# Optimization experiments

Measured on AMD Instinct MI355X. Metric: run time of the kernel, lower is better.

The kernel has to match this reference:

```python
import math
import jax, jax.numpy as jnp
from jax import lax
import numpy as np

D_MODEL = 2048
BATCH = 2
SEQ = 8192
DEPTH = 2

D_FF = 5632
NORM_EPS = 1e-6

W_LRU = 1024
LRU_HEADS = 8
LRU_BLOCK = W_LRU // LRU_HEADS
CONV_W = 4
CONV_PAD_L = 2
LRU_C = 8.0

W_MLSTM = 1024
MLSTM_HEADS = 4
MLSTM_DH = W_MLSTM // MLSTM_HEADS
MLSTM_CHUNK = 64

AB_SPLITS = (W_LRU, W_LRU, W_MLSTM, W_MLSTM, W_MLSTM, W_MLSTM, 4 * MLSTM_HEADS)
AB_IN = 2 * W_LRU + 4 * W_MLSTM + 4 * MLSTM_HEADS

GLA_HEADS = 4
GLA_DK = 128
GLA_DV = 256
GLA_QK = GLA_HEADS * GLA_DK
GLA_V = GLA_HEADS * GLA_DV
GLA_RANK = 16
GLA_TAU = 16.0
GLA_CHUNK = 64

S5_W = 1024
S5_GROUP = 16
S5_GROUPS = S5_W // S5_GROUP
S5_P = 64
S5_DT_MIN = 0.001
S5_DT_MAX = 0.1

CD_SPLITS = (GLA_QK, GLA_QK, GLA_V, GLA_V, 2 * GLA_RANK, S5_W)
CD_IN = 2 * GLA_QK + 2 * GLA_V + 2 * GLA_RANK + S5_W

MIX_OUT = W_LRU + W_MLSTM


def _split(t, sizes):
    bounds = [int(b) for b in np.cumsum(sizes)[:-1]]
    return jnp.split(t, bounds, axis=-1)


def rms_norm(x, g):
    xf = x.astype(jnp.float32)
    y = xf * lax.rsqrt(jnp.mean(xf * xf, axis=-1, keepdims=True) + NORM_EPS)
    return (y * g.astype(jnp.float32)).astype(x.dtype)


def headwise_rms_norm(t, g):
    y = t * lax.rsqrt(jnp.mean(t * t, axis=-1, keepdims=True) + NORM_EPS)
    return y.reshape(t.shape[:2] + (-1,)) * g


def swiglu(h, w_gu, w_down):
    g, u = jnp.split(h @ w_gu, 2, axis=-1)
    return (jax.nn.silu(g) * u) @ w_down


def _heads(t, n):
    return t.reshape(t.shape[:2] + (n, -1)).transpose(0, 2, 1, 3)


def _flip_seq(t):
    return jnp.flip(t, axis=2)


def _to_chunks(t, chunk):
    b, h, s = t.shape[:3]
    t = t.reshape((b, h, s // chunk, chunk) + t.shape[3:])
    return jnp.moveaxis(t, 2, 0)


def _from_chunks(t):
    nc, b, h, l = t.shape[:4]
    return jnp.moveaxis(t, 0, 2).reshape((b, h, nc * l) + t.shape[4:])


def _affine_combine(e1, e2):
    a1, b1 = e1
    a2, b2 = e2
    return a1 * a2, a2 * b1 + b2


def _complex_affine_combine(e1, e2):
    a1r, a1i, b1r, b1i = e1
    a2r, a2i, b2r, b2i = e2
    ar = a1r * a2r - a1i * a2i
    ai = a1r * a2i + a1i * a2r
    br = a2r * b1r - a2i * b1i + b2r
    bi = a2r * b1i + a2i * b1r + b2i
    return ar, ai, br, bi


def centred_depthwise_conv(x, w, b):
    c = x.shape[-1]
    y = lax.conv_general_dilated(
        x, w[:, None, :].astype(x.dtype), window_strides=(1,),
        padding=[(CONV_PAD_L, CONV_W - 1 - CONV_PAD_L)],
        dimension_numbers=('NWC', 'WIO', 'NWC'), feature_group_count=c)
    return y + b


def block_diag_linear(x, w, b):
    xh = x.reshape(x.shape[:2] + (LRU_HEADS, LRU_BLOCK))
    return jnp.einsum('bshi,hij->bshj', xh, w).reshape(x.shape) + b


def rg_lru_direction(x, w_r, b_r, w_i, b_i, lam, reverse):
    r = jax.nn.sigmoid(block_diag_linear(x, w_r, b_r))
    i = jax.nn.sigmoid(block_diag_linear(x, w_i, b_i))
    log_a = -LRU_C * r * jax.nn.softplus(-lam)
    a = jnp.exp(log_a)
    b = jnp.sqrt(-jnp.expm1(2.0 * log_a)) * (i * x)
    _, h = lax.associative_scan(_affine_combine, (a, b), axis=1, reverse=reverse)
    return h


def mlstm_chunkwise(q, k, v, ig, lf):
    bsz, nh, _, dh = q.shape
    L = MLSTM_CHUNK
    mask = jnp.tril(jnp.ones((L, L), dtype=bool))
    xs = tuple(_to_chunks(t, L) for t in (q, k, v, ig, lf))

    def step(carry, inp):
        c_st, n_st, m_st = carry
        qt, kt, vt, it, ft = inp
        cum = jnp.cumsum(ft, axis=-1)
        dmat = jnp.where(mask, cum[..., :, None] - cum[..., None, :] + it[..., None, :], -jnp.inf)
        m_inter = cum + m_st[..., None]
        m_t = jnp.maximum(jnp.max(dmat, axis=-1), m_inter)
        w_intra = jnp.exp(dmat - m_t[..., None])
        w_inter = jnp.exp(m_inter - m_t)
        s = jnp.einsum('bhtd,bhsd->bhts', qt, kt) * w_intra
        num = jnp.einsum('bhts,bhse->bhte', s, vt) + w_inter[..., None] * jnp.einsum('bhtd,bhde->bhte', qt, c_st)
        den = jnp.sum(s, axis=-1) + w_inter * jnp.einsum('bhtd,bhd->bht', qt, n_st)
        h = num / jnp.maximum(jnp.abs(den), jnp.exp(-m_t))[..., None]
        tot = cum[..., -1]
        dec_s = tot[..., None] - cum + it
        m_new = jnp.maximum(tot + m_st, jnp.max(dec_s, axis=-1))
        ws = jnp.exp(dec_s - m_new[..., None])
        wc = jnp.exp(tot + m_st - m_new)
        c_new = wc[..., None, None] * c_st + jnp.einsum('bhs,bhsd,bhse->bhde', ws, kt, vt)
        n_new = wc[..., None] * n_st + jnp.einsum('bhs,bhsd->bhd', ws, kt)
        return (c_new, n_new, m_new), h

    init = (jnp.zeros((bsz, nh, dh, dh), q.dtype), jnp.zeros((bsz, nh, dh), q.dtype),
            jnp.zeros((bsz, nh), q.dtype))
    _, hs = lax.scan(step, init, xs)
    return _from_chunks(hs)


def mixer_ab(h, w_in, conv_w, conv_b, lru_gate_w, lru_gate_b, lru_lambda, mlstm_gate_b, mlstm_norm, w_out):
    bsz, s, _ = h.shape
    proj = (h @ w_in).astype(jnp.float32)
    xr, gr, q, k, v, o, gates = _split(proj, AB_SPLITS)
    xr = centred_depthwise_conv(xr, conv_w, conv_b)
    h_lru = (rg_lru_direction(xr, lru_gate_w[0, 0], lru_gate_b[0, 0], lru_gate_w[0, 1], lru_gate_b[0, 1],
                              lru_lambda[0], False)
             + rg_lru_direction(xr, lru_gate_w[1, 0], lru_gate_b[1, 0], lru_gate_w[1, 1], lru_gate_b[1, 1],
                                lru_lambda[1], True))
    y_a = jax.nn.gelu(gr) * h_lru
    q = _heads(q, MLSTM_HEADS) * (MLSTM_DH ** -0.5)
    k = _heads(k, MLSTM_HEADS)
    v = _heads(v, MLSTM_HEADS)
    g = (gates.reshape(bsz, s, 2, 2, MLSTM_HEADS) + mlstm_gate_b).transpose(2, 3, 0, 4, 1)
    h_f = mlstm_chunkwise(q, k, v, g[0, 0], jax.nn.log_sigmoid(g[0, 1]))
    h_b = _flip_seq(mlstm_chunkwise(_flip_seq(q), _flip_seq(k), _flip_seq(v), _flip_seq(g[1, 0]),
                                    _flip_seq(jax.nn.log_sigmoid(g[1, 1]))))
    hm = headwise_rms_norm((h_f + h_b).transpose(0, 2, 1, 3), mlstm_norm)
    y_b = jax.nn.sigmoid(o) * hm
    y = jnp.concatenate([y_a, y_b], axis=-1)
    return y.astype(h.dtype) @ w_out


def gla_chunked(q, k, v, la):
    bsz, nh, _, dk = q.shape
    dv = v.shape[-1]
    L = GLA_CHUNK
    mask = jnp.tril(jnp.ones((L, L), dtype=bool))[..., None]
    xs = tuple(_to_chunks(t, L) for t in (q, k, v, la))

    def step(s_st, inp):
        qt, kt, vt, at = inp
        cum = jnp.cumsum(at, axis=2)
        rel = jnp.where(mask, cum[:, :, :, None, :] - cum[:, :, None, :, :], -jnp.inf)
        attn = jnp.einsum('bhtd,bhsd,bhtsd->bhts', qt, kt, jnp.exp(rel))
        o = jnp.einsum('bhts,bhse->bhte', attn, vt) + jnp.einsum('bhtd,bhde->bhte', qt * jnp.exp(cum), s_st)
        tot = cum[:, :, -1]
        s_new = jnp.exp(tot)[..., None] * s_st + jnp.einsum('bhsd,bhse->bhde', kt * jnp.exp(tot[:, :, None] - cum), vt)
        return s_new, o

    _, os_ = lax.scan(step, jnp.zeros((bsz, nh, dk, dv), q.dtype), xs)
    return _from_chunks(os_)


def s5_discretise(a_re, a_im, log_dt, b_re, b_im):
    dt = jnp.exp(log_dt)[:, None]
    mag = jnp.exp(dt * a_re)
    lr = mag * jnp.cos(dt * a_im)
    li = mag * jnp.sin(dt * a_im)
    den = a_re * a_re + a_im * a_im
    nr = lr - 1.0
    cr = (nr * a_re + li * a_im) / den
    ci = (li * a_re - nr * a_im) / den
    bbr = cr[..., None] * b_re - ci[..., None] * b_im
    bbi = cr[..., None] * b_im + ci[..., None] * b_re
    return lr, li, bbr, bbi


def s5_scan(ug, lr, li, bbr, bbi, reverse):
    bu_r = jnp.einsum('bsgc,gpc->bsgp', ug, bbr)
    bu_i = jnp.einsum('bsgc,gpc->bsgp', ug, bbi)
    ar = jnp.broadcast_to(lr, bu_r.shape)
    ai = jnp.broadcast_to(li, bu_r.shape)
    _, _, xr, xi = lax.associative_scan(_complex_affine_combine, (ar, ai, bu_r, bu_i), axis=1, reverse=reverse)
    return xr, xi


def s5_mixer(u, a_re, a_im, log_dt, b_re, b_im, c_re, c_im, d, w_glu):
    bsz, s, _ = u.shape
    ug = u.reshape(bsz, s, S5_GROUPS, S5_GROUP)
    fr, fi = s5_scan(ug, *s5_discretise(a_re[0], a_im[0], log_dt[0], b_re, b_im), False)
    br_, bi_ = s5_scan(ug, *s5_discretise(a_re[1], a_im[1], log_dt[1], b_re, b_im), True)
    xr = fr + br_
    xi = fi + bi_
    y = (jnp.einsum('bsgp,gcp->bsgc', xr, c_re) - jnp.einsum('bsgp,gcp->bsgc', xi, c_im)
         + d.reshape(S5_GROUPS, S5_GROUP) * ug)
    y = jax.nn.gelu(y.reshape(bsz, s, S5_W))
    return y * jax.nn.sigmoid(y @ w_glu)


def mixer_cd(h, w_in, gla_w_gate2, gla_gate_b, gla_norm, s5_a_re, s5_a_im, s5_log_dt,
             s5_b_re, s5_b_im, s5_c_re, s5_c_im, s5_d, s5_w_glu, w_out):
    bsz, s, _ = h.shape
    proj = (h @ w_in).astype(jnp.float32)
    q, k, v, r, glr, u = _split(proj, CD_SPLITS)
    q = _heads(q, GLA_HEADS) * (GLA_DK ** -0.5)
    k = _heads(k, GLA_HEADS)
    v = _heads(v, GLA_HEADS)
    low = glr.reshape(bsz, s, 2, GLA_RANK)
    gate_pre = jnp.einsum('bsdr,drk->dbsk', low, gla_w_gate2) + gla_gate_b[:, None, None, :]
    la = (jax.nn.log_sigmoid(gate_pre) / GLA_TAU).reshape(2, bsz, s, GLA_HEADS, GLA_DK).transpose(0, 1, 3, 2, 4)
    o_f = gla_chunked(q, k, v, la[0])
    o_b = _flip_seq(gla_chunked(_flip_seq(q), _flip_seq(k), _flip_seq(v), _flip_seq(la[1])))
    y_c = headwise_rms_norm((o_f + o_b).transpose(0, 2, 1, 3), gla_norm) * jax.nn.silu(r)
    y_d = s5_mixer(u, s5_a_re, s5_a_im, s5_log_dt, s5_b_re, s5_b_im, s5_c_re, s5_c_im, s5_d, s5_w_glu)
    y = jnp.concatenate([y_c, y_d], axis=-1)
    return y.astype(h.dtype) @ w_out

# ... rest of the reference not shown
```

## Files before the change

### kernel.hip

```cpp
#define DBG_SKIP 0
#define DBG_DUP 0
#define DBG_XSYNC 0
#include <hip/hip_runtime.h>
#include <hip/hip_cooperative_groups.h>
#include <cstdio>
#include <cstdint>
namespace cg = cooperative_groups;
namespace pg8 {
#define PG8_LAS __attribute__((address_space(3)))
typedef unsigned short bf16_t;
typedef short bf16x8 __attribute__((ext_vector_type(8)));
typedef float f32x4 __attribute__((ext_vector_type(4)));
typedef unsigned u32x4 __attribute__((ext_vector_type(4)));
constexpr int BM = 256, BK = 64, HALF = 128, HTB = HALF * BK * 2  , STAGE_BYTES = 8 * HTB, NXCD = 8, WGM = 8;

__host__ __device__ __forceinline__ int lds_byte(int r, int c) { const int st = (r >> 4) * 2 + (c >> 5), rr = r & 15, cc = c & 31, ob = rr * 64 + cc * 2; return st * 1024 + (ob ^ (((ob >> 9) & 1) << 5)); }
__host__ __device__ __forceinline__ void stage_rc(int b, int& R, int& C) { const int st = b / 1024, sb = b % 1024, swz = sb ^ (((sb >> 9) & 1) << 5); R = (st >> 1) * 16 + swz / 64; C = (st & 1) * 32 + (swz % 64) / 2; }
__host__ __device__ __forceinline__ int perm32(int rho) { const int n = rho >> 4, i = rho & 15; return 8 * (i >> 2) + 4 * n + (i & 3); }

struct Unit { int pm, pn; };
struct Gemm { const bf16_t* A; const bf16_t* Bt; int M, N, K; };

struct StaticOrder {
    int nM, nN, nwg, G, c;
// ... 468 lines not shown
#pragma unroll
            for (int k = 0; k < 4; ++k) { const bf16x8 av = *(const LAS bf16x8*)(XC + (16 * rt + (lane & 15)) * 136 + k * 32 + (lane >> 4) * 8);
#pragma unroll
                for (int g = 0; g < 4; ++g) acc[g] = mfma16(av, bfr[g][k], acc[g]); }
#pragma unroll
            for (int j = 0; j < 4; ++j) { const int t = 16 * rt + (lane >> 4) * 4 + j; const float xv = XF[t * 132 + j0 + (lane & 15)];
#pragma unroll
                for (int dir = 0; dir < 2; ++dir) { const float r = sigm(acc[dir * 2][j] + gb[dir * 2]), ii = sigm(acc[dir * 2 + 1][j] + gb[dir * 2 + 1]);
                    const float la = -8.0f * r * sp[dir]; const float x2 = 2.0f * la;
                    const float om = x2 > -0.3f ? -x2 * (1.0f + x2 * (0.5f + x2 * (0.16666667f + x2 * (0.041666668f + x2 * 0.008333334f)))) : 1.0f - __expf(x2);
                    const float bv = __builtin_amdgcn_sqrtf(om) * ii * xv; const unsigned o = (unsigned)dir * (unsigned)(T * 1024) + (unsigned)t * 1024u;
                    lap[o] = f2bf(la); bvp[o] = f2bf(bv); } }
        }
        __syncthreads();
    }
}
constexpr int LSEG = 128, LNSEG = SEQ / LSEG;
DI void lru_pass1(const Ctx& C, const bf16* LA, const bf16* BV, f32x2* AGG) {
    const int gt = (C.gw / NWAVES) * NTHR + C.tid, ngt = (C.ngw / NWAVES) * NTHR;
    for (int idx = gt; idx < BATCH * 2 * LNSEG * 512; idx += ngt) {
        const int ch = (idx & 511) * 2, sl = (idx >> 9) & (LNSEG - 1), dir = (idx >> 15) & 1, b = idx >> 16;
        float A0 = 1.f, H0 = 0.f, A1 = 1.f, H1 = 0.f;
        const size_t base = ((size_t)dir * T + (size_t)b * SEQ) * 1024 + ch;
#pragma unroll 16
        for (int i = 0; i < LSEG; ++i) { const int li = sl * LSEG + i, t = dir ? SEQ - 1 - li : li; const unsigned o = (unsigned)t * 1024u;
            const unsigned lw = *(const unsigned*)(LA + base + o), bw = *(const unsigned*)(BV + base + o);
            const float a0 = __expf(bflo(lw)), a1 = __expf(bfhi(lw)); A0 *= a0; H0 = a0 * H0 + bflo(bw); A1 *= a1; H1 = a1 * H1 + bfhi(bw); }
        *(f32x4*)(AGG + ((size_t)((b * 2 + dir) * LNSEG + sl)) * 1024 + ch) = (f32x4){A0, H0, A1, H1};
    }
}
DI void lru_pass3(const Ctx& C, const bf16* LA, const bf16* BV, const f32x2* AGG, const bf16* PROJ, float* HT, bf16* YMIX) {
    const int gt = (C.gw / NWAVES) * NTHR + C.tid, ngt = (C.ngw / NWAVES) * NTHR;
    for (int idx = gt; idx < BATCH * LNSEG * 512; idx += ngt) {
        const int ch = (idx & 511) * 2, seg = (idx >> 9) & (LNSEG - 1), b = idx >> 15;
        float h0 = 0.f, h1 = 0.f;
#pragma unroll 8
        for (int s = 0; s < seg; ++s) { const f32x4 e = *(const f32x4*)(AGG + ((size_t)((b * 2 + 0) * LNSEG + s)) * 1024 + ch); h0 = e.x * h0 + e.y; h1 = e.z * h1 + e.w; }
        const size_t tok0 = (size_t)b * SEQ + seg * LSEG; const bf16* la0 = LA + tok0 * 1024 + ch; const bf16* bv0 = BV + tok0 * 1024 + ch; bf16* yp = YMIX + tok0 * D + ch;
#pragma unroll 16
        for (int i = 0; i < LSEG; ++i) { const unsigned lw = *(const unsigned*)(la0 + i * 1024), bw = *(const unsigned*)(bv0 + i * 1024);
            h0 = __expf(bflo(lw)) * h0 + bflo(bw); h1 = __expf(bfhi(lw)) * h1 + bfhi(bw); *(unsigned*)(yp + i * D) = pk2(h0, h1); }
        h0 = 0.f; h1 = 0.f;
#pragma unroll 8
        for (int s = 0; s < LNSEG - 1 - seg; ++s) { const f32x4 e = *(const f32x4*)(AGG + ((size_t)((b * 2 + 1) * LNSEG + s)) * 1024 + ch); h0 = e.x * h0 + e.y; h1 = e.z * h1 + e.w; }
        const bf16* la1 = la0 + (size_t)T * 1024; const bf16* bv1 = bv0 + (size_t)T * 1024; const bf16* gp = PROJ + tok0 * AB_N + 1024 + ch;
#pragma unroll 16
        for (int i = LSEG - 1; i >= 0; --i) { const unsigned lw = *(const unsigned*)(la1 + i * 1024), bw = *(const unsigned*)(bv1 + i * 1024), gw = *(const unsigned*)(gp + (size_t)i * AB_N), fw = *(const unsigned*)(yp + i * D);
            h0 = __expf(bflo(lw)) * h0 + bflo(bw); h1 = __expf(bfhi(lw)) * h1 + bfhi(bw);
            *(unsigned*)(yp + i * D) = pk2(gelu_tanh(bflo(gw)) * (bflo(fw) + h0), gelu_tanh(bfhi(gw)) * (bfhi(fw) + h1)); }
    }
}

template <int ACT  > DI void hnorm_phase(const Ctx& C, const bf16* HF, const bf16* HB, const float* g, const bf16* gate, int ldg, bf16* Y  ) {
    for (int it0 = 2 * C.gw; it0 < T * 4; it0 += 2 * C.ngw) {
        v2u a[2], b[2], gt[2]; f32x4 gv[2]; size_t o[2]; int hh[2], tk[2];
#pragma unroll
        for (int u = 0; u < 2; ++u) { const int it = it0 + u; tk[u] = it >> 2; hh[u] = it & 3; o[u] = (size_t)tk[u] * 1024 + hh[u] * 256 + 4 * C.lane;
            a[u] = *(const v2u*)(HF + o[u]); b[u] = *(const v2u*)(HB + o[u]); gv[u] = *(const f32x4*)(g + hh[u] * 256 + 4 * C.lane); gt[u] = *(const v2u*)(gate + (size_t)tk[u] * ldg + hh[u] * 256 + 4 * C.lane); }
#pragma unroll
        for (int u = 0; u < 2; ++u) {
            float v[4] = {bflo(a[u].x) + bflo(b[u].x), bfhi(a[u].x) + bfhi(b[u].x), bflo(a[u].y) + bflo(b[u].y), bfhi(a[u].y) + bfhi(b[u].y)};
            const float rstd = 1.0f / sqrtf(wave_sum((v[0] * v[0] + v[1] * v[1]) + (v[2] * v[2] + v[3] * v[3])) * (1.0f / 256.0f) + EPS);
            float z[4] = {bflo(gt[u].x), bfhi(gt[u].x), bflo(gt[u].y), bfhi(gt[u].y)}, r[4];
#pragma unroll
            for (int i = 0; i < 4; ++i) { const float s = sigm(z[i]); r[i] = v[i] * rstd * gv[u][i] * (ACT == 0 ? s : z[i] * s); }
            v2u w; w.x = pk2(r[0], r[1]); w.y = pk2(r[2], r[3]); *(v2u*)(Y + (size_t)tk[u] * D + hh[u] * 256 + 4 * C.lane) = w; }
    }
}

#define TOKOF(c, l) ((size_t)b * SEQ + (size_t)(dir ? SEQ - 1 - ((c) * 64 + (l)) : ((c) * 64 + (l))))
DI float wave_incl_add(float v, int lane) {
#pragma unroll
    for (int o = 1; o < 64; o <<= 1) { const float t = __shfl_up(v, o); if (lane >= o) v += t; }
    return v;
}
DI float wave_incl_max(float v, int lane) {
#pragma unroll
    for (int o = 1; o < 64; o <<= 1) { const float t = __shfl_up(v, o); if (lane >= o) v = fmaxf(v, t); }
    return v;
}
#define LBAR() do { asm volatile("s_waitcnt lgkmcnt(0)" ::: "memory"); __builtin_amdgcn_s_barrier(); asm volatile("" ::: "memory"); } while (0)
DI void mlstm_pre(const Ctx& C, const bf16* PROJ, const float* GATES, f32x4* TAB, bf16* PP) {
    constexpr int LQ = 264, LT = 72;
    LAS bf16* Qs = (LAS bf16*)(C.lds); LAS bf16* Ks = (LAS bf16*)(C.lds + 33792); LAS float* sg = (LAS float*)(C.lds + 67584); LAS float* spm = sg + 64; LAS bf16* Ps = (LAS bf16*)(C.lds + 68096);
    const int tid = C.tid, lane = C.lane, w = C.wave; const float scale = 0.0625f;
    v4u qreg[4], kreg[4];
#define PRE_LOAD(it_) do { const int c = (it_) & 127, chain = (it_) >> 7, dir = chain & 1, h = (chain >> 1) & 3, b = chain >> 3; \
        _Pragma("unroll") for (int i = 0; i < 4; ++i) { const int idx = tid + NTHR * i, row = idx >> 5, cc = idx & 31; const bf16* p = PROJ + TOKOF(c, row) * AB_N + h * 256 + 8 * cc; \
            qreg[i] = *(const v4u*)(p + 2048); kreg[i] = *(const v4u*)(p + 3072); } } while (0)
    if ((int)blockIdx.x < 16 * (SEQ / 64)) PRE_LOAD((int)blockIdx.x);
    for (int item = blockIdx.x; item < 16 * (SEQ / 64); item += gridDim.x) {
        const int c = item & 127, chain = item >> 7, dir = chain & 1, h = (chain >> 1) & 3, b = chain >> 3;
        if (w == 0) { const size_t tok = TOKOF(c, lane); const float ig = GATES[tok * 16 + dir * 8 + h], fg = GATES[tok * 16 + dir * 8 + 4 + h];
            const float cum = wave_incl_add(logsigmoid_(fg), lane); const float g = ig - cum; const float pm = wave_incl_max(g, lane);
            TAB[(size_t)item * 64 + lane] = (f32x4){g, cum, pm, 0.f}; sg[lane] = g; spm[lane] = pm; }
#pragma unroll
        for (int i = 0; i < 4; ++i) { const int idx = tid + NTHR * i, row = idx >> 5, cc = idx & 31; *(LAS v4u*)(Qs + row * LQ + 8 * cc) = qreg[i]; *(LAS v4u*)(Ks + row * LQ + 8 * cc) = kreg[i]; }
        if (item + (int)gridDim.x < 16 * (SEQ / 64)) PRE_LOAD(item + (int)gridDim.x);
        __syncthreads();
#pragma unroll
        for (int q = 0; q < 2; ++q) { const int ti = 2 * w + q, tr = ti >> 2, tc = ti & 3;
            if (tc <= tr) { const f32x4 acc = mm16<8>(Qs + 16 * tr * LQ, LQ, Ks + 16 * tc * LQ, LQ, (f32x4){0.f, 0.f, 0.f, 0.f}, lane);
                const int s = 16 * tc + (lane & 15); const float gs = sg[s];
#pragma unroll
                for (int j = 0; j < 4; ++j) { const int t = 16 * tr + (lane >> 4) * 4 + j; Ps[t * LT + s] = f2bf((s <= t) ? acc[j] * scale * __expf(gs - spm[t]) : 0.f); }
            } else {
#pragma unroll
                for (int j = 0; j < 4; ++j) Ps[(16 * tr + (lane >> 4) * 4 + j) * LT + 16 * tc + (lane & 15)] = 0;
            } }
        __syncthreads();
        { const int row = tid >> 3, cc = tid & 7; *(v4u*)(PP + ((size_t)item * 64 + row) * 64 + 8 * cc) = *(const LAS v4u*)(Ps + row * LT + 8 * cc); }
        __syncthreads();
    }
}
#undef PRE_LOAD
template <bool INSYNC> DI void mlstm_phase(const Ctx& C, const bf16* PROJ, const f32x4* TAB, const bf16* PP, bf16* HF, bf16* HB, const XcdBarrier& xbar) {
    constexpr int LQ = 264, LT = 72;
    LAS bf16* Qs = (LAS bf16*)(C.lds); LAS bf16* KT = (LAS bf16*)(C.lds + 33792); LAS bf16* VT = (LAS bf16*)(C.lds + 70656); LAS bf16* Ps = (LAS bf16*)(C.lds + 75264);
    LAS bf16* ST = (LAS bf16*)(C.lds + 84480); LAS bf16* NB = (LAS bf16*)(C.lds + 101376); LAS float* SC = (LAS float*)(C.lds + 101888);
    LAS float* s_wi = SC, *s_ws = SC + 64, *s_enm = SC + 128, *s_cf = SC + 192, *s_misc = SC + 256;
    const int tid = C.tid, lane = C.lane, w = C.wave;
    const float scale = 0.0625f;
    const bf16x8 ones = {0x3F80, 0x3F80, 0x3F80, 0x3F80, 0x3F80, 0x3F80, 0x3F80, 0x3F80};
    for (int item = blockIdx.x; item < 128; item += gridDim.x) {
        const int chain = (item & 7) * 2 + (item >> 6), eb = (item >> 3) & 7, dir = chain & 1, h = (chain >> 1) & 3, b = chain >> 3;
        bf16* HO = dir ? HB : HF;
        f32x4 Sacc[2][2], nacc[2];
#pragma unroll
        for (int i = 0; i < 2; ++i) { nacc[i] = (f32x4){0.f, 0.f, 0.f, 0.f};
#pragma unroll
            for (int j = 0; j < 2; ++j) Sacc[i][j] = (f32x4){0.f, 0.f, 0.f, 0.f}; }
        float m_st = 0.f;
        for (int i = tid; i < 32 * LQ / 2; i += NTHR) ((LAS unsigned*)ST)[i] = 0u;
        if (tid < 128) ((LAS unsigned*)NB)[tid] = 0u;
        v4u qreg[4], ktr[4], preg; v2u vreg; f32x4 tg = (f32x4){0.f, 0.f, 0.f, 0.f};
#define MLSTM_LOAD(c) do { if (w == 0) tg = TAB[((size_t)chain * 128 + (c)) * 64 + lane]; \
            _Pragma("unroll") for (int i = 0; i < 4; ++i) { const int idx = tid + NTHR * i, row = idx >> 5, cc = idx & 31; qreg[i] = *(const v4u*)(PROJ + TOKOF((c), row) * AB_N + 2048 + h * 256 + 8 * cc); } \
            { const bf16* pt = PROJ + TOKOF((c), lane) * AB_N + h * 256; _Pragma("unroll") for (int i = 0; i < 4; ++i) ktr[i] = *(const v4u*)(pt + 3072 + 32 * w + 8 * i); \
              vreg = *(const v2u*)(pt + 4096 + eb * 32 + 4 * w); } \
            preg = *(const v4u*)(PP + (((size_t)chain * 128 + (c)) * 64 + (tid >> 3)) * 64 + 8 * (tid & 7)); } while (0)
        MLSTM_LOAD(0);
        __syncthreads();
        for (int c = 0; c < SEQ / 64; ++c) {
            if (INSYNC && (c == 43 || c == 86)) xcd_barrier(xbar);
            if (w == 0) { const float g = tg.x, cum = tg.y + tg.w, pm = tg.z;
                const float rr = -fmaxf(pm, m_st); const float gmax = __shfl(pm, 63), tot = __shfl(cum, 63); const float mm = fmaxf(m_st, gmax);
                s_wi[lane] = __expf(m_st + rr); s_ws[lane] = __expf(g - mm); s_enm[lane] = __expf(rr - cum); s_cf[lane] = __expf(pm + rr);
                if (lane == 0) { s_misc[0] = __expf(m_st - mm); s_misc[1] = tot + mm; } }
            LBAR();
            const float wc = s_misc[0]; m_st = s_misc[1];
#pragma unroll
            for (int i = 0; i < 4; ++i) { const int idx = tid + NTHR * i, row = idx >> 5, cc = idx & 31; *(LAS v4u*)(Qs + row * LQ + 8 * cc) = qreg[i]; }
            { const float ws = s_ws[lane];
#pragma unroll
                for (int i = 0; i < 4; ++i) { const v4u k = ktr[i]; LAS bf16* kt = KT + (32 * w + 8 * i) * LT + lane;
                    kt[0 * LT] = f2bf(bflo(k.x) * ws); kt[1 * LT] = f2bf(bfhi(k.x) * ws); kt[2 * LT] = f2bf(bflo(k.y) * ws); kt[3 * LT] = f2bf(bfhi(k.y) * ws);
                    kt[4 * LT] = f2bf(bflo(k.z) * ws); kt[5 * LT] = f2bf(bfhi(k.z) * ws); kt[6 * LT] = f2bf(bflo(k.w) * ws); kt[7 * LT] = f2bf(bfhi(k.w) * ws); }
                LAS bf16* vt = VT + (4 * w) * LT + lane; const v2u v = vreg;
                vt[0 * LT] = (bf16)(v.x & 0xffffu); vt[1 * LT] = (bf16)(v.x >> 16); vt[2 * LT] = (bf16)(v.y & 0xffffu); vt[3 * LT] = (bf16)(v.y >> 16); }
            *(LAS v4u*)(Ps + (tid >> 3) * LT + 8 * (tid & 7)) = preg;
            if (c + 1 < SEQ / 64) MLSTM_LOAD(c + 1);
            LBAR();
            const int fr = lane & 15, fq = lane >> 4;
            bf16x8 vf[2][2];
#pragma unroll
            for (int ct = 0; ct < 2; ++ct)
#pragma unroll
                for (int k = 0; k < 2; ++k) vf[ct][k] = *(const LAS bf16x8*)(VT + (16 * ct + fr) * LT + 32 * k + 8 * fq);
// ... 259 lines not shown
    return d;
}
template <int DIRN, int SUB> DI void s5_subtile(const LAS float* UF, LAS bf16* XT, float lr, float li, const f32x2 (&bb)[16], f32x2& x,
                                                const bf16x8 (&bfr)[4], f32x4& acc0, f32x4& acc1, int lane) {
#pragma unroll 1
    for (int i = 0; i < 32; ++i) { const int r = DIRN ? 31 - i : i;
        x = s5_step((const LAS f32x4*)(UF + (32 * SUB + r) * 16), bb, lr, li, x);
        const unsigned pkd = pk2(x.x, x.y); XT[r * 136 + lane] = (bf16)(pkd & 0xffffu); XT[r * 136 + 64 + lane] = (bf16)(pkd >> 16); }
#pragma unroll
    for (int ks = 0; ks < 4; ++ks) { const bf16x8 a0 = *(const LAS bf16x8*)(XT + (lane & 15) * 136 + 32 * ks + 8 * (lane >> 4)), a1 = *(const LAS bf16x8*)(XT + (16 + (lane & 15)) * 136 + 32 * ks + 8 * (lane >> 4));
        acc0 = mfma16(a0, bfr[ks], acc0); acc1 = mfma16(a1, bfr[ks], acc1); }
}
template <int DIRN> DI void s5_dir(const S5P& P, const f32x2* END, const LAS float* UF, LAS bf16* XT, int b, int seg, int g, const bf16x8 (&bfr)[4], f32x4 (&acc)[8], int lane) {
    float lr, li; f32x2 bb[16]; s5_disc(P, DIRN, g, lane, lr, li, bb);
    const int sl = DIRN ? SNSEG - 1 - seg : seg; float xr = 0.f, xi = 0.f;
    { float Lr = lr, Li = li;
#pragma unroll
        for (int i = 0; i < 7; ++i) { const float nr = Lr * Lr - Li * Li, ni = 2.0f * Lr * Li; Lr = nr; Li = ni; }
#pragma unroll 8
        for (int j = 0; j < sl; ++j) { const float* ep = (const float*)END + ((size_t)((b * 2 + DIRN) * SNSEG + j)) * 8192 + g * 128 + lane; const f32x2 e = {ep[0], ep[64]}; const float nr = Lr * xr - Li * xi + e.x, ni = Lr * xi + Li * xr + e.y; xr = nr; xi = ni; } }
    f32x2 x = {xr, xi};
    if (DIRN == 0) { s5_subtile<0, 0>(UF, XT, lr, li, bb, x, bfr, acc[0], acc[1], lane); s5_subtile<0, 1>(UF, XT, lr, li, bb, x, bfr, acc[2], acc[3], lane);
                     s5_subtile<0, 2>(UF, XT, lr, li, bb, x, bfr, acc[4], acc[5], lane); s5_subtile<0, 3>(UF, XT, lr, li, bb, x, bfr, acc[6], acc[7], lane); }
    else {           s5_subtile<1, 3>(UF, XT, lr, li, bb, x, bfr, acc[6], acc[7], lane); s5_subtile<1, 2>(UF, XT, lr, li, bb, x, bfr, acc[4], acc[5], lane);
                     s5_subtile<1, 1>(UF, XT, lr, li, bb, x, bfr, acc[2], acc[3], lane); s5_subtile<1, 0>(UF, XT, lr, li, bb, x, bfr, acc[0], acc[1], lane); }
}
DI void s5_passC(const Ctx& C, const S5P& P, const bf16* PROJ, const f32x2* END, bf16* YG  , int item_lo, int item_hi) {
    LAS float* UF = (LAS float*)(C.lds + C.wave * 16896); LAS bf16* XT = (LAS bf16*)(C.lds + C.wave * 16896 + 8192);
    for (int item = item_lo + C.gw; item < item_hi; item += C.ngw) {
        int lane = C.lane; asm volatile("" : "+v"(lane));
        const int g = item & 63, seg = (item >> 6) & (SNSEG - 1), b = item >> 12; const size_t tok0 = (size_t)b * SEQ + seg * SSEG;
#pragma unroll
        for (int i = 0; i < 4; ++i) { const int q = lane + 64 * i, tl = q >> 1, hf = q & 1; const v4u v = *(const v4u*)(PROJ + ((size_t)g * T + tok0 + tl) * 16 + hf * 8);
            *(LAS f32x4*)(UF + tl * 16 + hf * 8) = (f32x4){bflo(v.x), bfhi(v.x), bflo(v.y), bfhi(v.y)}; *(LAS f32x4*)(UF + tl * 16 + hf * 8 + 4) = (f32x4){bflo(v.z), bfhi(v.z), bflo(v.w), bfhi(v.w)}; }
        bf16x8 bfr[4];
#pragma unroll
        for (int ks = 0; ks < 4; ++ks) { const float* src = (ks < 2 ? P.c_re : P.c_im) + (size_t)(g * 16 + (lane & 15)) * 64 + 32 * (ks & 1) + 8 * (lane >> 4); const f32x4 a = *(const f32x4*)src, bq = *(const f32x4*)(src + 4);
            const float sg = ks < 2 ? 1.0f : -1.0f; v4u w; w.x = pk2(sg * a.x, sg * a.y); w.y = pk2(sg * a.z, sg * a.w); w.z = pk2(sg * bq.x, sg * bq.y); w.w = pk2(sg * bq.z, sg * bq.w); bfr[ks] = __builtin_bit_cast(bf16x8, w); }
        f32x4 acc[8];
#pragma unroll
        for (int r = 0; r < 8; ++r) acc[r] = (f32x4){0.f, 0.f, 0.f, 0.f};
        s5_dir<0>(P, END, UF, XT, b, seg, g, bfr, acc, lane);
        s5_dir<1>(P, END, UF, XT, b, seg, g, bfr, acc, lane);
        const float dv = P.d[g * 16 + (lane & 15)];
#pragma unroll
        for (int r = 0; r < 8; ++r)
#pragma unroll
            for (int j = 0; j < 4; ++j) { const int t = 16 * r + (lane >> 4) * 4 + j; const float y = acc[r][j] + dv * UF[t * 16 + (lane & 15)]; YG[(tok0 + t) * 1024 + g * 16 + (lane & 15)] = f2bf(gelu_tanh(y)); }
        asm volatile("s_waitcnt lgkmcnt(0)" ::: "memory");
    }
}
DI void zero_half(const Ctx& C, bf16* Y  ) { for (int it = C.gw; it < T; it += C.ngw) { v4u z = {0u, 0u, 0u, 0u}; *(v4u*)(Y + (size_t)it * D + 16 * C.lane) = z; *(v4u*)(Y + (size_t)it * D + 16 * C.lane + 8) = z; } }
struct Args { const float* in[32]; float* out; unsigned char* ws; int ph_lo, ph_hi; };
constexpr int N_PHASES = 3 + 5 + 2 + 2 + 5 + 2 + 1;

__global__ void __launch_bounds__(NTHR, 2) hybrid_fwd(Args args) {
    extern __shared__ __attribute__((aligned(16))) unsigned char lds_raw[];
    cg::grid_group grid = cg::this_grid();
    LAS unsigned char* const lds0 = (LAS unsigned char*)lds_raw;
    volatile LAS unsigned* xst = (volatile LAS unsigned*)(lds0 + LDS_BYTES - 16);
    if (threadIdx.x == 0) { xst[0] = 0u; xst[1] = 0u; }
    unsigned* barw = (unsigned*)args.ws;
    if (blockIdx.x == 0) for (int i = threadIdx.x; i < XCD_BAR_WORDS; i += NTHR) barw[i] = 0u;
    __syncthreads();
    XcdBarrier xbar; xbar.bar = barw; xbar.x = 0u; xbar.st = xst;
    const int lo = args.ph_lo, hi = args.ph_hi; int ph = 0;
#define X outl
#define GATES ((float*)(wsl + WS_GATES))
#define AGG ((f32x2*)(wsl + WS_AGG))
#define WGT ((bf16*)(wsl + WS_WGT))
#define W_MIN ((bf16*)(wsl + WS_MIN))
#define W_MOUT ((bf16*)(wsl + WS_MOUT))
#define W_GLU ((bf16*)(wsl + WS_GLU))
#define W_LRU ((bf16*)(wsl + WS_LRUW))
#define HN ((bf16*)(wsl + WS_HN))
#define YMIX ((bf16*)(wsl + WS_YMIX))
#define BIG ((bf16*)(wsl + WS_BIG))
#define HF ((bf16*)(wsl + WS_HF))
#define HB ((bf16*)(wsl + WS_HB))
#define GP (wsl + WS_GP)
#define W_GU ((bf16*)(wsl + WS_GU) + (size_t)f * (2 * FF) * D)
#define W_DN ((bf16*)(wsl + WS_DN) + (size_t)f * D * FF)
#define ROWSS ((pg8::rowss_t*)(wsl + WS_CAR))
#define ROWSS_ (ROWSS + (size_t)(l == 0 ? 0 : 3) * T)
#define LA ((bf16*)GP)
#define BV ((bf16*)(GP + 64 * MiB))
#define CUM ((float*)GP)
#define SEND ((f32x2*)(GP + 64 * MiB))
#define YG ((bf16*)(GP + 80 * MiB))
#define MKP const S5P P{args.in[21], args.in[22], args.in[23], args.in[24], args.in[25], args.in[26], args.in[27], args.in[28]}
#define PH_BEGIN if (ph >= lo && ph < hi) { Ctx C; { int t_ = threadIdx.x; asm volatile("" : "+v"(t_)); C.lds = lds0; C.tid = t_; C.lane = t_ & 63; C.wave = __builtin_amdgcn_readfirstlane(t_ >> 6); C.gw = blockIdx.x * NWAVES + C.wave; C.ngw = gridDim.x * NWAVES; } unsigned char* wsl = args.ws; float* outl = args.out; asm volatile("" : "+s"(wsl), "+s"(outl));
#define PH_END } if (ph >= lo && ph + 1 < hi) { if (ph == 0) { grid.sync(); xbar = xcd_barrier_post(barw, xst); } else xcd_barrier(xbar); } ++ph;
    for (int st = 0; st < 6; ++st) {
        const int l = st / 3, k = st % 3;
        if (k == 1 && (DBG_SKIP & (1 << l))) { ph += 5; continue; }
        if (k != 1) {
            const int f = k >> 1;
            if (st == 0) {
            PH_BEGIN
                REP(1) {
                if (st == 0) { for (int i = blockIdx.x * NTHR + C.tid; i < 6 * T; i += gridDim.x * NTHR) ROWSS[i] = 0ull; }
                if (k == 0) {
                    if (l == 0) { conv_gu(C, args.in[2], (bf16*)(wsl + WS_GU)); conv_gu(C, args.in[6], (bf16*)(wsl + WS_GU) + (size_t)(2 * FF) * D);
                        conv_plain(C, args.in[3], D, FF, D, 1 << 30, 0, (bf16*)(wsl + WS_DN)); conv_plain(C, args.in[7], D, FF, D, 1 << 30, 0, (bf16*)(wsl + WS_DN) + (size_t)D * FF);
                        conv_plain(C, args.in[8], AB_LD, D, AB_N, 1 << 30, 0, W_MIN); conv_plain(C, args.in[16], D, D, D, 1 << 30, 0, W_MOUT); conv_small(C, args.in[8], AB_LD, AB_N, 16, WGT);
                        for (int m = 0; m < 32; ++m) conv_plain(C, args.in[11] + (size_t)m * 128 * 128, 128, 128, 128, 1 << 30, 0, W_LRU + (size_t)m * 128 * 128); }
                }
                if (st == 0) rms_rows_bf16(C, args.in[0], args.in[1], HN); }
            PH_END
            }
            PH_BEGIN REP(2) { pg8::Gemm g{HN, W_GU, T, 2 * FF, D}; pg8::StaticOrder S; S.init(T, 2 * FF, gridDim.x, blockIdx.x); pg8::EpiSwiglu E{BIG, FF, st == 0 ? nullptr : ROWSS + (size_t)(st == 2 ? 1 : st == 3 ? 2 : 4) * T};
                pg8::gemm_phase<pg8::EpiSwiglu, pg8::StaticOrder, true, true>(C.lds, g, S, E); }
            PH_END
            PH_BEGIN { pg8::Gemm g{BIG, W_DN, T, D, FF}; pg8::StaticOrder S; S.init(T, D, gridDim.x, blockIdx.x); pg8::EpiResid E{st == 0 ? args.in[0] : X, X, D, 0.5f, st == 5 ? nullptr : HN, st == 0 ? args.in[4] : st == 2 ? args.in[1] + D : args.in[4] + D, ROWSS + (size_t)(st == 0 ? 0 : st == 2 ? 2 : 3) * T};
                pg8::gemm_phase<pg8::EpiResid, pg8::StaticOrder, false, true>(C.lds, g, S, E); }
            PH_END
        } else if (l == 0) {
            PH_BEGIN REP(256) { gate_gemm<1>(C, HN, WGT, args.in[14], GATES, ROWSS_); asm volatile("s_waitcnt vmcnt(0)" ::: "memory"); __syncthreads();
                pg8::Gemm g{HN, W_MIN, T, AB_N, D}; pg8::StaticOrder S; S.init(T, AB_N, gridDim.x, blockIdx.x); pg8::EpiStoreBf16 E{BIG, AB_N, ROWSS_, nullptr, 0};
                pg8::gemm_phase<pg8::EpiStoreBf16, pg8::StaticOrder, true, true>(C.lds, g, S, E); }
            PH_END
            PH_BEGIN REP(1024) mlstm_pre(C, BIG, GATES, (f32x4*)HN, HN + 2 * MiB); PH_END
            PH_BEGIN
                REP(8192) {
                if (blockIdx.x < 128) mlstm_phase<false>(C, BIG, (const f32x4*)HN, HN + 2 * MiB, HF, HB, xbar);
                else { Ctx C2 = C; C2.gw = (blockIdx.x - 128) * NWAVES + C.wave; C2.ngw = (gridDim.x - 128) * NWAVES;
                    REP(16384) lru_gate_phase(C2, BIG, args.in[9], args.in[10], W_LRU, args.in[12], args.in[13], LA, BV); half_barrier(barw + 16, gridDim.x - 128);
                    REP(32768) lru_pass1(C2, LA, BV, AGG); half_barrier(barw + 80, gridDim.x - 128);
                    REP(65536) lru_pass3(C2, LA, BV, AGG, BIG, nullptr, YMIX);
                    __syncthreads();
                    conv_gu(C2, args.in[2] + (size_t)D * 2 * FF, (bf16*)(wsl + WS_GU)); conv_plain(C2, args.in[3] + (size_t)FF * D, D, FF, D, 1 << 30, 0, (bf16*)(wsl + WS_DN));
                    conv_plain(C2, args.in[17], CD_LD, D, CD_N, 3072, 32, W_MIN); conv_small(C2, args.in[17], CD_LD, 3072, 32, WGT); conv_plain(C2, args.in[29], 1024, 1024, 1024, 1 << 30, 0, W_GLU); } }
            PH_END
            PH_BEGIN REP(128) hnorm_phase<0>(C, HF, HB, args.in[15], BIG + 5120, AB_N, YMIX + 1024); PH_END
            PH_BEGIN { pg8::Gemm g{YMIX, W_MOUT, T, D, D}; pg8::StaticOrder S; S.init(T, D, gridDim.x, blockIdx.x); pg8::EpiResid E{X, X, D, 1.0f, HN, args.in[5], ROWSS_ + (size_t)1 * T};
                pg8::gemm_phase<pg8::EpiResid, pg8::StaticOrder, false, true>(C.lds, g, S, E); }
            PH_END
        } else {
            PH_BEGIN REP(256) { { MKP; s5_gen_G(C, P, HF); }
                gate_gemm<2>(C, HN, WGT, nullptr, GATES, ROWSS_); asm volatile("s_waitcnt vmcnt(0)" ::: "memory"); __syncthreads();
                pg8::Gemm g{HN, W_MIN, T, CD_N, D}; pg8::StaticOrder S; S.init(T, CD_N, gridDim.x, blockIdx.x); pg8::EpiStoreBf16 E{BIG, CD_N, ROWSS_, YMIX, 3072};
                pg8::gemm_phase<pg8::EpiStoreBf16, pg8::StaticOrder, true, true>(C.lds, g, S, E); }
            PH_END
            PH_BEGIN MKP; REP(64) { gla_cum_phase(C, GATES, args.in[18], args.in[19], CUM, BIG, HN, BIG + 64 * MiB, BIG + 80 * MiB); __syncthreads(); } REP(32) s5_end_gemm(C, YMIX, HF, (float*)SEND);
                __syncthreads();
                conv_gu(C, args.in[6] + (size_t)D * 2 * FF, (bf16*)(wsl + WS_GU) + (size_t)(2 * FF) * D); conv_plain(C, args.in[7] + (size_t)FF * D, D, FF, D, 1 << 30, 0, (bf16*)(wsl + WS_DN) + (size_t)D * FF);
                conv_plain(C, args.in[30], D, D, D, 1 << 30, 0, W_MOUT); PH_END
            PH_BEGIN
                MKP;
                REP(4096) {
                constexpr int S5_SPLIT = 6144;
                if (blockIdx.x < 128) { gla_phase(C, BIG, CUM, HN, BIG + 64 * MiB, BIG + 80 * MiB, HF, HB); __syncthreads();
                    Ctx C2 = C; C2.ngw = 128 * NWAVES; s5_passC(C2, P, YMIX, SEND, YG, S5_SPLIT, BATCH * SNSEG * 64); }
                else { Ctx C2 = C; C2.gw = (blockIdx.x - 128) * NWAVES + C.wave; C2.ngw = (gridDim.x - 128) * NWAVES; s5_passC(C2, P, YMIX, SEND, YG, 0, S5_SPLIT); } }
            PH_END
            PH_BEGIN REP(2048) { hnorm_phase<1>(C, HF, HB, args.in[20], BIG + 2048, CD_N, YMIX); asm volatile("s_waitcnt vmcnt(0)" ::: "memory"); __syncthreads();
                pg8::Gemm g{YG, W_GLU, T, 1024, 1024}; pg8::StaticOrder S; S.init(T, 1024, gridDim.x, blockIdx.x); pg8::EpiGlu E{YG, 1024, YMIX + 1024, D};
                pg8::gemm_phase<pg8::EpiGlu, pg8::StaticOrder, true, true>(C.lds, g, S, E); }
            PH_END
            PH_BEGIN { pg8::Gemm g{YMIX, W_MOUT, T, D, D}; pg8::StaticOrder S; S.init(T, D, gridDim.x, blockIdx.x); pg8::EpiResid E{X, X, D, 1.0f, HN, args.in[5] + D, ROWSS_ + (size_t)1 * T};
                pg8::gemm_phase<pg8::EpiResid, pg8::StaticOrder, false, true>(C.lds, g, S, E); }
            PH_END
        }
    }
    for (int xs_ = 0; xs_ < DBG_XSYNC; ++xs_) xcd_barrier(xbar);
    PH_BEGIN REP(512) rms_rows_f32(C, X, args.in[31]); PH_END
#undef PH_BEGIN
#undef PH_END
}
#undef X
#undef GATES
#undef AGG
#undef WGT
#undef W_MIN
#undef W_MOUT
#undef W_GLU
#undef W_LRU
#undef HN
#undef YMIX
#undef BIG
#undef HF
#undef HB
#undef GP
#undef W_GU
#undef W_DN
#undef ROWSS
#undef ROWSS_
#undef LA
#undef BV
#undef CUM
#undef SEND
#undef YG
#undef MKP

#ifndef MULTI_LAUNCH
#define MULTI_LAUNCH 0
#endif
extern "C" void kernel_launch(void* const* d_in, const int* in_sizes, int n_in, void* d_out, int out_size, void* d_ws, size_t ws_size, hipStream_t stream) {
    static int grid = 0;
    if (grid == 0) {
        if (n_in != 32 || out_size != T * D || ws_size < WS_END) { fprintf(stderr, "kernel_launch: unexpected shapes (n_in %d out %d ws %zu)\n", n_in, out_size, ws_size); grid = -1; return; }
        int dev = 0, cus = 0, per_cu = 0;
        (void)hipGetDevice(&dev); (void)hipDeviceGetAttribute(&cus, hipDeviceAttributeMultiprocessorCount, dev);
        if (hipFuncSetAttribute((const void*)hybrid_fwd, hipFuncAttributeMaxDynamicSharedMemorySize, LDS_BYTES) != hipSuccess) { fprintf(stderr, "kernel_launch: hipFuncSetAttribute failed\n"); grid = -1; return; }
        if (hipOccupancyMaxActiveBlocksPerMultiprocessor(&per_cu, (const void*)hybrid_fwd, NTHR, LDS_BYTES) != hipSuccess || per_cu < 1) { fprintf(stderr, "kernel_launch: occupancy query gave %d\n", per_cu); per_cu = 1; }
        (void)hipGetLastError();
        grid = cus * 1;
    }
    if (grid < 0) return;
    Args a{};
    for (int i = 0; i < 32; ++i) a.in[i] = (const float*)d_in[i];
    a.out = (float*)d_out; a.ws = (unsigned char*)d_ws;
#if MULTI_LAUNCH
    for (int p = 0; p < N_PHASES; ++p) { a.ph_lo = p; a.ph_hi = p + 1; hipLaunchKernelGGL(hybrid_fwd, dim3(grid), dim3(NTHR), LDS_BYTES, stream, a); }
#else
    a.ph_lo = 0; a.ph_hi = N_PHASES;
    void* kargs[] = {&a};
    const hipError_t e = hipLaunchCooperativeKernel((const void*)hybrid_fwd, dim3(grid), dim3(NTHR), kargs, LDS_BYTES, stream);
    if (e != hipSuccess) fprintf(stderr, "kernel_launch: cooperative launch failed: %s (grid %d)\n", hipGetErrorString(e), grid);
#endif
}
```

Measured before the change: 6.750 ms.

## Move barrier init to host memset, relocate weight conversion, drop prefetch and unrolling

The barrier words are now zeroed by a host-side memset before the cooperative launch, so the initial grid.sync after phase 0 is dropped and every phase boundary uses the XCD barrier. The layer-1 weight conversions move out of the GLA cumulative phase into a new standalone phase at the start of stage 3, which adds one phase boundary. The register prefetch of Q/K in mlstm_pre and the two-item unrolling in hnorm_phase are both removed in favour of simpler direct loads. Together these cut grid-wide sync overhead and the serial work inside the GLA phase, but they give up memory-latency hiding in the two rewritten loops.

New measurement: 6.728 ms. No clear change (-0.3%).

```diff
diff --git a/kernel.hip b/kernel.hip
--- a/kernel.hip
+++ b/kernel.hip
@@ -544,20 +544,15 @@
 }
 
 template <int ACT  > DI void hnorm_phase(const Ctx& C, const bf16* HF, const bf16* HB, const float* g, const bf16* gate, int ldg, bf16* Y  ) {
-    for (int it0 = 2 * C.gw; it0 < T * 4; it0 += 2 * C.ngw) {
-        v2u a[2], b[2], gt[2]; f32x4 gv[2]; size_t o[2]; int hh[2], tk[2];
-#pragma unroll
-        for (int u = 0; u < 2; ++u) { const int it = it0 + u; tk[u] = it >> 2; hh[u] = it & 3; o[u] = (size_t)tk[u] * 1024 + hh[u] * 256 + 4 * C.lane;
-            a[u] = *(const v2u*)(HF + o[u]); b[u] = *(const v2u*)(HB + o[u]); gv[u] = *(const f32x4*)(g + hh[u] * 256 + 4 * C.lane); gt[u] = *(const v2u*)(gate + (size_t)tk[u] * ldg + hh[u] * 256 + 4 * C.lane); }
-#pragma unroll
-        for (int u = 0; u < 2; ++u) {
-            float v[4] = {bflo(a[u].x) + bflo(b[u].x), bfhi(a[u].x) + bfhi(b[u].x), bflo(a[u].y) + bflo(b[u].y), bfhi(a[u].y) + bfhi(b[u].y)};
-            const float rstd = 1.0f / sqrtf(wave_sum((v[0] * v[0] + v[1] * v[1]) + (v[2] * v[2] + v[3] * v[3])) * (1.0f / 256.0f) + EPS);
-            float z[4] = {bflo(gt[u].x), bfhi(gt[u].x), bflo(gt[u].y), bfhi(gt[u].y)}, r[4];
-#pragma unroll
-            for (int i = 0; i < 4; ++i) { const float s = sigm(z[i]); r[i] = v[i] * rstd * gv[u][i] * (ACT == 0 ? s : z[i] * s); }
-            v2u w; w.x = pk2(r[0], r[1]); w.y = pk2(r[2], r[3]); *(v2u*)(Y + (size_t)tk[u] * D + hh[u] * 256 + 4 * C.lane) = w; }
-    }
+    for (int it = C.gw; it < T * 4; it += C.ngw) { const int tok = it >> 2, h = it & 3; const size_t o = (size_t)tok * 1024 + h * 256 + 4 * C.lane;
+        const v2u a = *(const v2u*)(HF + o), b = *(const v2u*)(HB + o);
+        float v[4] = {bflo(a.x) + bflo(b.x), bfhi(a.x) + bfhi(b.x), bflo(a.y) + bflo(b.y), bfhi(a.y) + bfhi(b.y)};
+        const float rstd = 1.0f / sqrtf(wave_sum((v[0] * v[0] + v[1] * v[1]) + (v[2] * v[2] + v[3] * v[3])) * (1.0f / 256.0f) + EPS);
+        const f32x4 gv = *(const f32x4*)(g + h * 256 + 4 * C.lane); const v2u gt = *(const v2u*)(gate + (size_t)tok * ldg + h * 256 + 4 * C.lane);
+        float z[4] = {bflo(gt.x), bfhi(gt.x), bflo(gt.y), bfhi(gt.y)}, r[4];
+#pragma unroll
+        for (int i = 0; i < 4; ++i) { const float s = sigm(z[i]); r[i] = v[i] * rstd * gv[i] * (ACT == 0 ? s : z[i] * s); }
+        v2u w; w.x = pk2(r[0], r[1]); w.y = pk2(r[2], r[3]); *(v2u*)(Y + (size_t)tok * D + h * 256 + 4 * C.lane) = w; }
 }
 
 #define TOKOF(c, l) ((size_t)b * SEQ + (size_t)(dir ? SEQ - 1 - ((c) * 64 + (l)) : ((c) * 64 + (l))))
@@ -576,19 +571,14 @@
     constexpr int LQ = 264, LT = 72;
     LAS bf16* Qs = (LAS bf16*)(C.lds); LAS bf16* Ks = (LAS bf16*)(C.lds + 33792); LAS float* sg = (LAS float*)(C.lds + 67584); LAS float* spm = sg + 64; LAS bf16* Ps = (LAS bf16*)(C.lds + 68096);
     const int tid = C.tid, lane = C.lane, w = C.wave; const float scale = 0.0625f;
-    v4u qreg[4], kreg[4];
-#define PRE_LOAD(it_) do { const int c = (it_) & 127, chain = (it_) >> 7, dir = chain & 1, h = (chain >> 1) & 3, b = chain >> 3; \
-        _Pragma("unroll") for (int i = 0; i < 4; ++i) { const int idx = tid + NTHR * i, row = idx >> 5, cc = idx & 31; const bf16* p = PROJ + TOKOF(c, row) * AB_N + h * 256 + 8 * cc; \
-            qreg[i] = *(const v4u*)(p + 2048); kreg[i] = *(const v4u*)(p + 3072); } } while (0)
-    if ((int)blockIdx.x < 16 * (SEQ / 64)) PRE_LOAD((int)blockIdx.x);
     for (int item = blockIdx.x; item < 16 * (SEQ / 64); item += gridDim.x) {
         const int c = item & 127, chain = item >> 7, dir = chain & 1, h = (chain >> 1) & 3, b = chain >> 3;
         if (w == 0) { const size_t tok = TOKOF(c, lane); const float ig = GATES[tok * 16 + dir * 8 + h], fg = GATES[tok * 16 + dir * 8 + 4 + h];
             const float cum = wave_incl_add(logsigmoid_(fg), lane); const float g = ig - cum; const float pm = wave_incl_max(g, lane);
             TAB[(size_t)item * 64 + lane] = (f32x4){g, cum, pm, 0.f}; sg[lane] = g; spm[lane] = pm; }
 #pragma unroll
-        for (int i = 0; i < 4; ++i) { const int idx = tid + NTHR * i, row = idx >> 5, cc = idx & 31; *(LAS v4u*)(Qs + row * LQ + 8 * cc) = qreg[i]; *(LAS v4u*)(Ks + row * LQ + 8 * cc) = kreg[i]; }
-        if (item + (int)gridDim.x < 16 * (SEQ / 64)) PRE_LOAD(item + (int)gridDim.x);
+        for (int i = 0; i < 4; ++i) { const int idx = tid + NTHR * i, row = idx >> 5, cc = idx & 31; const bf16* p = PROJ + TOKOF(c, row) * AB_N + h * 256 + 8 * cc;
+            *(LAS v4u*)(Qs + row * LQ + 8 * cc) = *(const v4u*)(p + 2048); *(LAS v4u*)(Ks + row * LQ + 8 * cc) = *(const v4u*)(p + 3072); }
         __syncthreads();
 #pragma unroll
         for (int q = 0; q < 2; ++q) { const int ti = 2 * w + q, tr = ti >> 2, tc = ti & 3;
@@ -605,7 +595,6 @@
         __syncthreads();
     }
 }
-#undef PRE_LOAD
 template <bool INSYNC> DI void mlstm_phase(const Ctx& C, const bf16* PROJ, const f32x4* TAB, const bf16* PP, bf16* HF, bf16* HB, const XcdBarrier& xbar) {
     constexpr int LQ = 264, LT = 72;
     LAS bf16* Qs = (LAS bf16*)(C.lds); LAS bf16* KT = (LAS bf16*)(C.lds + 33792); LAS bf16* VT = (LAS bf16*)(C.lds + 70656); LAS bf16* Ps = (LAS bf16*)(C.lds + 75264);
@@ -971,7 +960,7 @@
 }
 DI void zero_half(const Ctx& C, bf16* Y  ) { for (int it = C.gw; it < T; it += C.ngw) { v4u z = {0u, 0u, 0u, 0u}; *(v4u*)(Y + (size_t)it * D + 16 * C.lane) = z; *(v4u*)(Y + (size_t)it * D + 16 * C.lane + 8) = z; } }
 struct Args { const float* in[32]; float* out; unsigned char* ws; int ph_lo, ph_hi; };
-constexpr int N_PHASES = 3 + 5 + 2 + 2 + 5 + 2 + 1;
+constexpr int N_PHASES = 3 + 5 + 2 + 3 + 5 + 2 + 1;
 
 __global__ void __launch_bounds__(NTHR, 2) hybrid_fwd(Args args) {
     extern __shared__ __attribute__((aligned(16))) unsigned char lds_raw[];
@@ -980,9 +969,9 @@
     volatile LAS unsigned* xst = (volatile LAS unsigned*)(lds0 + LDS_BYTES - 16);
     if (threadIdx.x == 0) { xst[0] = 0u; xst[1] = 0u; }
     unsigned* barw = (unsigned*)args.ws;
-    if (blockIdx.x == 0) for (int i = threadIdx.x; i < XCD_BAR_WORDS; i += NTHR) barw[i] = 0u;
     __syncthreads();
-    XcdBarrier xbar; xbar.bar = barw; xbar.x = 0u; xbar.st = xst;
+    XcdBarrier xbar = xcd_barrier_post(barw, xst);
+    if (args.ph_lo < 0) grid.sync();
     const int lo = args.ph_lo, hi = args.ph_hi; int ph = 0;
 #define X outl
 #define GATES ((float*)(wsl + WS_GATES))
@@ -1009,13 +998,13 @@
 #define YG ((bf16*)(GP + 80 * MiB))
 #define MKP const S5P P{args.in[21], args.in[22], args.in[23], args.in[24], args.in[25], args.in[26], args.in[27], args.in[28]}
 #define PH_BEGIN if (ph >= lo && ph < hi) { Ctx C; { int t_ = threadIdx.x; asm volatile("" : "+v"(t_)); C.lds = lds0; C.tid = t_; C.lane = t_ & 63; C.wave = __builtin_amdgcn_readfirstlane(t_ >> 6); C.gw = blockIdx.x * NWAVES + C.wave; C.ngw = gridDim.x * NWAVES; } unsigned char* wsl = args.ws; float* outl = args.out; asm volatile("" : "+s"(wsl), "+s"(outl));
-#define PH_END } if (ph >= lo && ph + 1 < hi) { if (ph == 0) { grid.sync(); xbar = xcd_barrier_post(barw, xst); } else xcd_barrier(xbar); } ++ph;
+#define PH_END } if (ph >= lo && ph + 1 < hi) xcd_barrier(xbar); ++ph;
     for (int st = 0; st < 6; ++st) {
         const int l = st / 3, k = st % 3;
         if (k == 1 && (DBG_SKIP & (1 << l))) { ph += 5; continue; }
         if (k != 1) {
             const int f = k >> 1;
-            if (st == 0) {
+            if (st == 0 || st == 3) {
             PH_BEGIN
                 REP(1) {
                 if (st == 0) { for (int i = blockIdx.x * NTHR + C.tid; i < 6 * T; i += gridDim.x * NTHR) ROWSS[i] = 0ull; }
@@ -1024,6 +1013,8 @@
                         conv_plain(C, args.in[3], D, FF, D, 1 << 30, 0, (bf16*)(wsl + WS_DN)); conv_plain(C, args.in[7], D, FF, D, 1 << 30, 0, (bf16*)(wsl + WS_DN) + (size_t)D * FF);
                         conv_plain(C, args.in[8], AB_LD, D, AB_N, 1 << 30, 0, W_MIN); conv_plain(C, args.in[16], D, D, D, 1 << 30, 0, W_MOUT); conv_small(C, args.in[8], AB_LD, AB_N, 16, WGT);
                         for (int m = 0; m < 32; ++m) conv_plain(C, args.in[11] + (size_t)m * 128 * 128, 128, 128, 128, 1 << 30, 0, W_LRU + (size_t)m * 128 * 128); }
+                    else { conv_gu(C, args.in[6] + (size_t)D * 2 * FF, (bf16*)(wsl + WS_GU) + (size_t)(2 * FF) * D); conv_plain(C, args.in[7] + (size_t)FF * D, D, FF, D, 1 << 30, 0, (bf16*)(wsl + WS_DN) + (size_t)D * FF);
+                        conv_plain(C, args.in[30], D, D, D, 1 << 30, 0, W_MOUT); }
                 }
                 if (st == 0) rms_rows_bf16(C, args.in[0], args.in[1], HN); }
             PH_END
@@ -1061,10 +1052,7 @@
                 pg8::Gemm g{HN, W_MIN, T, CD_N, D}; pg8::StaticOrder S; S.init(T, CD_N, gridDim.x, blockIdx.x); pg8::EpiStoreBf16 E{BIG, CD_N, ROWSS_, YMIX, 3072};
                 pg8::gemm_phase<pg8::EpiStoreBf16, pg8::StaticOrder, true, true>(C.lds, g, S, E); }
             PH_END
-            PH_BEGIN MKP; REP(64) { gla_cum_phase(C, GATES, args.in[18], args.in[19], CUM, BIG, HN, BIG + 64 * MiB, BIG + 80 * MiB); __syncthreads(); } REP(32) s5_end_gemm(C, YMIX, HF, (float*)SEND);
-                __syncthreads();
-                conv_gu(C, args.in[6] + (size_t)D * 2 * FF, (bf16*)(wsl + WS_GU) + (size_t)(2 * FF) * D); conv_plain(C, args.in[7] + (size_t)FF * D, D, FF, D, 1 << 30, 0, (bf16*)(wsl + WS_DN) + (size_t)D * FF);
-                conv_plain(C, args.in[30], D, D, D, 1 << 30, 0, W_MOUT); PH_END
+            PH_BEGIN MKP; REP(64) { gla_cum_phase(C, GATES, args.in[18], args.in[19], CUM, BIG, HN, BIG + 64 * MiB, BIG + 80 * MiB); __syncthreads(); } REP(32) s5_end_gemm(C, YMIX, HF, (float*)SEND); PH_END
             PH_BEGIN
                 MKP;
                 REP(4096) {
@@ -1134,6 +1122,7 @@
     for (int p = 0; p < N_PHASES; ++p) { a.ph_lo = p; a.ph_hi = p + 1; hipLaunchKernelGGL(hybrid_fwd, dim3(grid), dim3(NTHR), LDS_BYTES, stream, a); }
 #else
     a.ph_lo = 0; a.ph_hi = N_PHASES;
+    if (hipMemsetAsync(d_ws, 0, 16384, stream) != hipSuccess) { fprintf(stderr, "kernel_launch: hipMemsetAsync of the barrier words failed\n"); return; }
     void* kargs[] = {&a};
     const hipError_t e = hipLaunchCooperativeKernel((const void*)hybrid_fwd, dim3(grid), dim3(NTHR), kargs, LDS_BYTES, stream);
     if (e != hipSuccess) fprintf(stderr, "kernel_launch: cooperative launch failed: %s (grid %d)\n", hipGetErrorString(e), grid);
```
